# Optimization experiments

Measured on AMD Instinct MI355X. Metric: run time of the kernel, lower is better.

## Reference

```python
"""Hybrid bidirectional encoder trunk: DEPTH layers, each = adaLN-modulated pre-RMSNorm parallel-mixer sub-layer
(differential attention with rotary || bidirectional S5 diagonal state space + GLU, merged by per-channel sigmoid gates,
one output projection) followed by an adaLN-modulated pre-RMSNorm ConvFFN sub-layer; final RMSNorm.

Inputs:  x (BATCH, SEQ, D_MODEL) float32, c (BATCH, D_MODEL) float32 conditioning vector, plus per-layer parameters
         stacked along a leading DEPTH axis.
Output:  (BATCH, SEQ, D_MODEL)
"""
import math
import jax, jax.numpy as jnp
from jax import lax

D_MODEL = 1024
BATCH = 8
SEQ = 4096
DEPTH = 2

N_HEADS = 8
HEAD_DIM = 64
ROPE_THETA = 10000.0
Q_BLOCK = 128
SSM_WIDTH = 512
SSM_GROUP = 16
SSM_GROUPS = SSM_WIDTH // SSM_GROUP
SSM_STATE = 64
DT_MIN = 1e-3
DT_MAX = 1e-1
D_FF = 2816
CONV_WIDTH = 3
EPS = 1e-6
SUBLN_EPS = 1e-5

QK_WIDTH = 2 * N_HEADS * HEAD_DIM
V_WIDTH = N_HEADS * 2 * HEAD_DIM
SPLIT_IDX = [QK_WIDTH, 2 * QK_WIDTH, 2 * QK_WIDTH + V_WIDTH,
             2 * QK_WIDTH + V_WIDTH + SSM_WIDTH, 2 * QK_WIDTH + V_WIDTH + SSM_WIDTH + D_MODEL]
IN_WIDTH = 2 * QK_WIDTH + V_WIDTH + SSM_WIDTH + 2 * D_MODEL


def rmsnorm(x, w, eps=EPS):
    xf = x.astype(jnp.float32)
    y = xf * lax.rsqrt(jnp.mean(xf * xf, axis=-1, keepdims=True) + eps)
    return (y * w.astype(jnp.float32)).astype(x.dtype)


def rope_tables(seq):
    half = HEAD_DIM // 2
    inv_freq = ROPE_THETA ** (-jnp.arange(0, half, dtype=jnp.float32) / half)
    ang = jnp.arange(seq, dtype=jnp.float32)[:, None] * inv_freq[None, :]
    return jnp.cos(ang)[:, None, :], jnp.sin(ang)[:, None, :]


def apply_rope(x, cos, sin):
    half = HEAD_DIM // 2
    x1, x2 = x[..., :half], x[..., half:]
    out = jnp.concatenate([x1 * cos - x2 * sin, x2 * cos + x1 * sin], axis=-1)
    return out.astype(x.dtype)


def diff_attention(q, k, v, lam, sub_w, lambda_init):
    B, S = q.shape[0], q.shape[1]
    nb = S // Q_BLOCK
    scale = 1.0 / math.sqrt(HEAD_DIM)
    qb = q.reshape(B, nb, Q_BLOCK, 2 * N_HEADS, HEAD_DIM).transpose(1, 0, 2, 3, 4)

    def attend_block(qblk):
        s = jnp.einsum('bqhd,bkhd->bhqk', qblk, k).astype(jnp.float32) * scale
        p = jax.nn.softmax(s, axis=-1).reshape(B, N_HEADS, 2, Q_BLOCK, S)
        a = p[:, :, 0] - lam * p[:, :, 1]
        return jnp.einsum('bhqk,bkhe->bqhe', a.astype(v.dtype), v)

    o = lax.map(attend_block, qb)
    o = o.transpose(1, 0, 2, 3, 4).reshape(B, S, N_HEADS, 2 * HEAD_DIM)
    o = rmsnorm(o, sub_w, SUBLN_EPS) * (1.0 - lambda_init)
    return o.reshape(B, S, V_WIDTH)


def s5_direction(u, lam_re, lam_im, log_dt, b_re, b_im, c_re, c_im, reverse):
    S = u.shape[0]
    lam_re = lam_re.astype(jnp.float32)
    lam_im = lam_im.astype(jnp.float32)
    dt = jnp.exp(log_dt.astype(jnp.float32))[:, None]
    mag = jnp.exp(lam_re * dt)
    ang = lam_im * dt
    abar_re = mag * jnp.cos(ang)
    abar_im = mag * jnp.sin(ang)
    den = lam_re * lam_re + lam_im * lam_im
    nr = abar_re - 1.0
    ni = abar_im
    f_re = (nr * lam_re + ni * lam_im) / den
    f_im = (ni * lam_re - nr * lam_im) / den
    b_re = b_re.astype(jnp.float32)
    b_im = b_im.astype(jnp.float32)
    bb_re = f_re[..., None] * b_re - f_im[..., None] * b_im
    bb_im = f_re[..., None] * b_im + f_im[..., None] * b_re
    bu_re = jnp.einsum('sbgn,gpn->sbgp', u, bb_re)
    bu_im = jnp.einsum('sbgn,gpn->sbgp', u, bb_im)
    G, P = abar_re.shape
    a_re = jnp.broadcast_to(abar_re[None, None], (S, 1, G, P))
    a_im = jnp.broadcast_to(abar_im[None, None], (S, 1, G, P))

    def combine(e1, e2):
        a1r, a1i, b1r, b1i = e1
        a2r, a2i, b2r, b2i = e2
        return (a2r * a1r - a2i * a1i,
                a2r * a1i + a2i * a1r,
                a2r * b1r - a2i * b1i + b2r,
                a2r * b1i + a2i * b1r + b2i)

    _, _, xr, xi = lax.associative_scan(combine, (a_re, a_im, bu_re, bu_im), axis=0, reverse=reverse)
    return (jnp.einsum('sbgp,gnp->sbgn', xr, c_re.astype(jnp.float32))
            - jnp.einsum('sbgp,gnp->sbgn', xi, c_im.astype(jnp.float32)))


def bidirectional_s5(u, lam_re, lam_im, log_dt, b_re, b_im, c_re, c_im, d_skip):
    B, S, _ = u.shape
    us = u.astype(jnp.float32).transpose(1, 0, 2).reshape(S, B, SSM_GROUPS, SSM_GROUP)
    y_fwd = s5_direction(us, lam_re[0], lam_im[0], log_dt[0], b_re[0], b_im[0], c_re[0], c_im[0], False)
    y_bwd = s5_direction(us, lam_re[1], lam_im[1], log_dt[1], b_re[1], b_im[1], c_re[1], c_im[1], True)
    y = y_fwd + y_bwd + d_skip.astype(jnp.float32).reshape(SSM_GROUPS, SSM_GROUP) * us
    return y.reshape(S, B, SSM_WIDTH).transpose(1, 0, 2).astype(u.dtype)


def depthwise_conv_centred(x, w, b):
    xp = jnp.pad(x, ((0, 0), (1, 1), (0, 0)))
    return xp[:, :-2] * w[0] + xp[:, 1:-1] * w[1] + xp[:, 2:] * w[2] + b


def setup_inputs(seed: int = 0) -> dict:
    key = jax.random.key(seed)
    ks = jax.random.split(key, 32)
    f32 = jnp.float32
    L, G, P, N = DEPTH, SSM_GROUPS, SSM_STATE, SSM_GROUP

    def nrm(k, shape, scale):
        return jax.random.normal(k, shape, f32) * scale

    n_idx = jnp.arange(P, dtype=f32)
    lam_re = -0.5 + 0.01 * jax.random.normal(ks[14], (L, 2, G, P), f32)
    lam_im = math.pi * n_idx + 0.01 * jax.random.normal(ks[15], (L, 2, G, P), f32)
    log_dt = jax.random.uniform(ks[16], (L, 2, G), f32, math.log(DT_MIN), math.log(DT_MAX))
    inv_sqrt2 = 1.0 / math.sqrt(2.0)

    return {
        "x": nrm(ks[0], (BATCH, SEQ, D_MODEL), 1.0),
        "c": nrm(ks[1], (BATCH, D_MODEL), 1.0),
        "norm1_w": 1.0 + nrm(ks[2], (L, D_MODEL), 0.01),
        "norm2_w": 1.0 + nrm(ks[3], (L, D_MODEL), 0.01),
        "ada_w": nrm(ks[4], (L, D_MODEL, 6 * D_MODEL), D_MODEL ** -0.5),
        "ada_b": nrm(ks[5], (L, 6 * D_MODEL), 0.01),
        "w_in": nrm(ks[6], (L, D_MODEL, IN_WIDTH), D_MODEL ** -0.5),
        "lam_q1": nrm(ks[7], (L, HEAD_DIM), 0.1),
        "lam_k1": nrm(ks[8], (L, HEAD_DIM), 0.1),
        "lam_q2": nrm(ks[9], (L, HEAD_DIM), 0.1),
        "lam_k2": nrm(ks[10], (L, HEAD_DIM), 0.1),
        "subln_w": 1.0 + nrm(ks[11], (L, 2 * HEAD_DIM), 0.01),
        "w_attn_out": nrm(ks[12], (L, V_WIDTH, D_MODEL), V_WIDTH ** -0.5),
        "ssm_lam_re": lam_re,
        "ssm_lam_im": lam_im,
        "ssm_log_dt": log_dt,
        "ssm_b_re": nrm(ks[17], (L, 2, G, P, N), N ** -0.5 * inv_sqrt2),
        "ssm_b_im": nrm(ks[18], (L, 2, G, P, N), N ** -0.5 * inv_sqrt2),
        "ssm_c_re": nrm(ks[19], (L, 2, G, N, P), P ** -0.5 * inv_sqrt2),
        "ssm_c_im": nrm(ks[20], (L, 2, G, N, P), P ** -0.5 * inv_sqrt2),
        "ssm_d": nrm(ks[21], (L, SSM_WIDTH), 1.0),
        "w_glu_a": nrm(ks[22], (L, SSM_WIDTH, D_MODEL), SSM_WIDTH ** -0.5),
        "w_glu_b": nrm(ks[23], (L, SSM_WIDTH, D_MODEL), SSM_WIDTH ** -0.5),
        "w_out": nrm(ks[24], (L, D_MODEL, D_MODEL), D_MODEL ** -0.5),
        "w_up": nrm(ks[25], (L, D_MODEL, 2 * D_FF), D_MODEL ** -0.5),
        "conv_w": nrm(ks[26], (L, CONV_WIDTH, 2 * D_FF), CONV_WIDTH ** -0.5),
        "conv_b": nrm(ks[27], (L, 2 * D_FF), 0.01),
        "w_down": nrm(ks[28], (L, D_FF, D_MODEL), D_FF ** -0.5),
        "final_w": 1.0 + nrm(ks[29], (D_MODEL,), 0.01),
    }


def reference(x, c, norm1_w, norm2_w, ada_w, ada_b, w_in, lam_q1, lam_k1, lam_q2, lam_k2, subln_w,
              w_attn_out, ssm_lam_re, ssm_lam_im, ssm_log_dt, ssm_b_re, ssm_b_im, ssm_c_re, ssm_c_im,
              ssm_d, w_glu_a, w_glu_b, w_out, w_up, conv_w, conv_b, w_down, final_w):
    B, S, _ = x.shape
    cos, sin = rope_tables(S)
    c_act = jax.nn.silu(c)
    for l in range(DEPTH):
        lambda_init = 0.8 - 0.6 * math.exp(-0.3 * l)
        mod = c_act @ ada_w[l] + ada_b[l]
        shift1, scale1, gate1, shift2, scale2, gate2 = [m[:, None, :] for m in jnp.split(mod, 6, axis=-1)]

        h = rmsnorm(x, norm1_w[l]) * (1.0 + scale1) + shift1
        proj = h @ w_in[l]
        q, k, v, u, g_attn, g_ssm = jnp.split(proj, SPLIT_IDX, axis=-1)

        q = apply_rope(q.reshape(B, S, 2 * N_HEADS, HEAD_DIM), cos, sin)
        k = apply_rope(k.reshape(B, S, 2 * N_HEADS, HEAD_DIM), cos, sin)
        v = v.reshape(B, S, N_HEADS, 2 * HEAD_DIM)
        lam = (jnp.exp(jnp.sum(lam_q1[l] * lam_k1[l]).astype(jnp.float32))
               - jnp.exp(jnp.sum(lam_q2[l] * lam_k2[l]).astype(jnp.float32)) + lambda_init)
        o_attn = diff_attention(q, k, v, lam, subln_w[l], lambda_init) @ w_attn_out[l]

        y = bidirectional_s5(u, ssm_lam_re[l], ssm_lam_im[l], ssm_log_dt[l], ssm_b_re[l], ssm_b_im[l],
                             ssm_c_re[l], ssm_c_im[l], ssm_d[l])
        y = jax.nn.gelu(y)
        o_ssm = (y @ w_glu_a[l]) * jax.nn.sigmoid(y @ w_glu_b[l])

        merged = jax.nn.sigmoid(g_attn) * o_attn + jax.nn.sigmoid(g_ssm) * o_ssm
        x = x + gate1 * (merged @ w_out[l])

        h = rmsnorm(x, norm2_w[l]) * (1.0 + scale2) + shift2
        up = depthwise_conv_centred(h @ w_up[l], conv_w[l], conv_b[l])
        val, gt = jnp.split(up, 2, axis=-1)
        x = x + gate2 * ((jax.nn.silu(gt) * val) @ w_down[l])
    return rmsnorm(x, final_w)
```

## Files before the change

### kernel.hip

```cpp
#include <hip/hip_runtime.h>
#include <hip/hip_cooperative_groups.h>
#include <cstdio>
#include <cstdint>
namespace cg = cooperative_groups;

#define LAS __attribute__((address_space(3)))
typedef unsigned short bf16_t;
typedef short bf16x8 __attribute__((ext_vector_type(8)));
typedef short s16x4 __attribute__((ext_vector_type(4)));
typedef float f32x2 __attribute__((ext_vector_type(2)));
typedef float f32x4 __attribute__((ext_vector_type(4)));
typedef float f32x16 __attribute__((ext_vector_type(16)));
typedef unsigned u32x2 __attribute__((ext_vector_type(2)));
typedef unsigned u32x4 __attribute__((ext_vector_type(4)));

constexpr int NB = 8, SEQ = 4096, DM = 1024, T = NB * SEQ, DFF = 2816, NUP = 2 * DFF, NWAVES = 8, NTHR = 512;
constexpr int CH = 32, NCH = SEQ / CH, KX = 768;
constexpr size_t MiB = 1u << 20;
constexpr size_t WS_KMAX = 64 * 1024, WS_MOD = 1 * MiB, WS_ROPE = 2 * MiB, WS_PW = 3 * MiB, WS_BB = 5 * MiB, WS_KM = 6 * MiB;
constexpr size_t WS_WQKVU = 8 * MiB, WS_WG = 15 * MiB, WS_WAO = 19 * MiB, WS_WGLU = 21 * MiB, WS_WOUT = 23 * MiB, WS_WUP = 25 * MiB, WS_WDOWN = 36 * MiB;
constexpr size_t WS_TMAT = 42 * MiB, WS_EMAT = 66 * MiB, WS_XN = 74 * MiB;
constexpr size_t WS_Q = 138 * MiB, WS_K = 202 * MiB, WS_V = 266 * MiB, WS_UEXT = 330 * MiB, WS_XLOC = 378 * MiB, WS_SCR = 410 * MiB;
constexpr size_t WS_UP = 138 * MiB, WS_ACT = 314 * MiB, WS_END = 490 * MiB;
constexpr int LDS_BYTES = 147456;

struct Params {
    const float* in[29];
    float* out;
    unsigned char* ws;
};
enum { I_X = 0, I_C, I_N1W, I_N2W, I_ADAW, I_ADAB, I_WIN, I_LQ1, I_LK1, I_LQ2, I_LK2, I_SUBW, I_WAO, I_SLRE, I_SLIM, I_SLDT, I_SBRE, I_SBIM, I_SCRE, I_SCIM, I_SD,
       I_WGA, I_WGB, I_WOUT, I_WUP, I_CONVW, I_CONVB, I_WDOWN, I_FINW };

__device__ __forceinline__ unsigned cvt_pk_bf16(float lo, float hi) { unsigned r; asm volatile("v_cvt_pk_bf16_f32 %0, %1, %2" : "=v"(r) : "v"(lo), "v"(hi)); return r; }
__device__ __forceinline__ float bf_lo(unsigned w) { return __uint_as_float(w << 16); }
__device__ __forceinline__ float bf_hi(unsigned w) { return __uint_as_float(w & 0xffff0000u); }
__device__ __forceinline__ float sigmoidf_(float x) { return 1.0f / (1.0f + __expf(-x)); }
__device__ __forceinline__ float gelu_tanh(float x) { const float z = 0.7978845608028654f * (x + 0.044715f * x * x * x); return x / (1.0f + __expf(-2.0f * z)); }
__device__ __forceinline__ float shfl_xor_l(float v, int x, int lane) { return __uint_as_float((unsigned)__builtin_amdgcn_ds_bpermute((lane ^ x) << 2, (int)__float_as_uint(v))); }
__device__ __forceinline__ float wave_sum(float v, int lane) {
#pragma unroll
    for (int o = 1; o < 64; o <<= 1) v += shfl_xor_l(v, o, lane);
    return v;
}

namespace pg8 {
constexpr int BM = 256, BK = 64, HALF = 128, HTB = HALF * BK * 2, NXCD = 8, WGM = 8;
__host__ __device__ __forceinline__ int lds_byte(int r, int c) { const int st = (r >> 4) * 2 + (c >> 5), rr = r & 15, cc = c & 31, ob = rr * 64 + cc * 2; return st * 1024 + (ob ^ (((ob >> 9) & 1) << 5)); }
__host__ __device__ __forceinline__ void stage_rc(int b, int& R, int& C) { const int st = b / 1024, sb = b % 1024, swz = sb ^ (((sb >> 9) & 1) << 5); R = (st >> 1) * 16 + swz / 64; C = (st & 1) * 32 + (swz % 64) / 2; }

struct Unit { int pm, pn, grp; };
struct Gemm { const bf16_t* A; const bf16_t* Bt; int lda, ldb, K, nM, nN, ngrp; };
struct Order {
    int nM, nN, ngrp, nwg, G, c;
    __device__ void init(const Gemm& g, int G_, int c_) { nM = g.nM; nN = g.nN; ngrp = g.ngrp; nwg = nM * nN * ngrp; G = G_; c = c_; }
    __device__ bool next(int i, Unit& u) const {
        const long L = (long)i * G + c; if (L >= nwg) return false;
        if (ngrp == 1) {
            int wgid = (int)L; { const int q = nwg / NXCD, r = nwg % NXCD, xcd = wgid % NXCD, off = wgid / NXCD; wgid = (xcd < r ? xcd * (q + 1) : r * (q + 1) + (xcd - r) * q) + off; }
            const int nig = WGM * nN, gid = wgid / nig, fm = gid * WGM, gsz = (nM - fm) < WGM ? (nM - fm) : WGM;
            u.pm = fm + ((wgid % nig) % gsz); u.pn = (wgid % nig) / gsz; u.grp = 0;
        } else {
            const int per = nM * nN; const int w = (int)(L % per); u.grp = (int)(L / per); u.pm = w % nM; u.pn = w / nM;
        }
        return true;
    }
};

struct Epi {
    int mode, layer;
    bf16_t *Q, *Kb, *Vb, *Uext, *Y, *UPh;
    float* xloc; const float* rope; const float* gate; const float* base; float* xout;
    __device__ __forceinline__ void operator()(const f32x4 (&acc)[2][2][4][2], const Unit& u, int wr, int wc, int fr, int fq) const {
        const int colt = u.pn * BM;
#pragma unroll
        for (int ai = 0; ai < 2; ++ai)
#pragma unroll
            for (int m = 0; m < 4; ++m) {
                const int rl = ai * HALF + wr * 64 + m * 16 + fr;
                const int row = u.pm * BM + rl;
#pragma unroll
                for (int bj = 0; bj < 2; ++bj)
#pragma unroll
                    for (int n = 0; n < 2; ++n) {
                        const int cl = bj * HALF + wc * 32 + n * 16 + fq * 4;
                        const f32x4 v = acc[ai][bj][m][n];
                        if (mode == 1) {
                            if (colt < 2048) {
                                bf16_t* dst = colt < 1024 ? Q : Kb; const int cc = (colt & 1023) + cl; const int s = row & (SEQ - 1); const int i = (cc & 63) >> 1;
                                const f32x4 cs = *(const f32x4*)(rope + ((size_t)s * 32 + i) * 2);
                                const float o0 = v[0] * cs[0] - v[1] * cs[1], o1 = v[1] * cs[0] + v[0] * cs[1], o2 = v[2] * cs[2] - v[3] * cs[3], o3 = v[3] * cs[2] + v[2] * cs[3];
                                u32x2 w; w.x = cvt_pk_bf16(o0, o1); w.y = cvt_pk_bf16(o2, o3); *(u32x2*)(dst + (size_t)row * DM + cc) = w;
                            } else if (colt < 3072) {
                                u32x2 w; w.x = cvt_pk_bf16(v[0], v[1]); w.y = cvt_pk_bf16(v[2], v[3]); *(u32x2*)(Vb + (size_t)row * DM + (colt - 2048) + cl) = w;
                            } else {
                                const int uc = colt - 3072 + cl, g = uc >> 4, ni = uc & 15; const int b = row >> 12, s = row & (SEQ - 1), ch = s >> 5, sl = s & 31;
                                u32x2 w; w.x = cvt_pk_bf16(v[0], v[1]); w.y = cvt_pk_bf16(v[2], v[3]);
                                *(u32x2*)(Uext + ((size_t)(g * (NB * NCH) + b * NCH + ch)) * KX + sl * 16 + ni) = w;
                            }
                        } else if (mode == 2) {
                            *(f32x4*)(xloc + ((size_t)(u.grp * (NB * NCH) + row)) * 256 + cl) = v;
                        } else if (mode == 3) {
                            const int b = row >> 7, ch = row & 127; const int nn = colt + cl, t = nn >> 4, no = nn & 15; const size_t tok = (size_t)b * SEQ + ch * CH + t;
                            u32x2 w; w.x = cvt_pk_bf16(gelu_tanh(v[0]), gelu_tanh(v[1])); w.y = cvt_pk_bf16(gelu_tanh(v[2]), gelu_tanh(v[3]));
                            *(u32x2*)(Y + tok * 512 + u.grp * 16 + no) = w;
                        } else if (mode == 4) {
                            bf16_t* dst = colt < 1024 ? Kb : Vb; const int cc = (colt & 1023) + cl;
                            u32x2 w; w.x = cvt_pk_bf16(sigmoidf_(v[0]), sigmoidf_(v[1])); w.y = cvt_pk_bf16(sigmoidf_(v[2]), sigmoidf_(v[3])); *(u32x2*)(dst + (size_t)row * DM + cc) = w;
                        } else if (mode == 5) {
                            if (n == 0) {
                                const f32x4 bv = acc[ai][bj][m][1]; const int cc = u.pn * 128 + bj * 64 + wc * 16 + fq * 4; bf16_t* p = Vb + (size_t)row * DM + cc;
                                const u32x2 sg = *(const u32x2*)p;
                                u32x2 w; w.x = cvt_pk_bf16(v[0] * sigmoidf_(bv[0]) * bf_lo(sg.x), v[1] * sigmoidf_(bv[1]) * bf_hi(sg.x));
                                w.y = cvt_pk_bf16(v[2] * sigmoidf_(bv[2]) * bf_lo(sg.y), v[3] * sigmoidf_(bv[3]) * bf_hi(sg.y)); *(u32x2*)p = w;
                            }
                        } else if (mode == 6) {
                            const int cc = colt + cl; bf16_t* p = Kb + (size_t)row * DM + cc; const u32x2 sg = *(const u32x2*)p; const u32x2 os = *(const u32x2*)(Vb + (size_t)row * DM + cc);
                            u32x2 w; w.x = cvt_pk_bf16(bf_lo(sg.x) * v[0] + bf_lo(os.x), bf_hi(sg.x) * v[1] + bf_hi(os.x)); w.y = cvt_pk_bf16(bf_lo(sg.y) * v[2] + bf_lo(os.y), bf_hi(sg.y) * v[3] + bf_hi(os.y));
                            *(u32x2*)p = w;
                        } else if (mode == 7) {
                            const int cc = colt + cl; const int b = row >> 12; const f32x4 gt = *(const f32x4*)(gate + (size_t)b * 6144 + cc); const size_t off = (size_t)row * DM + cc;
                            const f32x4 bs = *(const f32x4*)(base + off); *(f32x4*)(xout + off) = bs + gt * v;
                        } else {
                            u32x2 w; w.x = cvt_pk_bf16(v[0], v[1]); w.y = cvt_pk_bf16(v[2], v[3]); *(u32x2*)(UPh + (size_t)row * NUP + colt + cl) = w;
                        }
                    }
            }
    }
};

__device__ __forceinline__ void gemm_phase(LAS unsigned char* lds, const Gemm g, const Order& S, const Epi& E) {
    int tid = threadIdx.x; asm volatile("" : "+v"(tid));
    const int wid = __builtin_amdgcn_readfirstlane(tid >> 6), lane = tid & 63, wr = wid >> 2, wc = wid & 3, fr = lane & 15, fq = lane >> 4;
    const int K = g.K, nt = K / BK;
    unsigned voffA[2], voffB[2];
#pragma unroll
    for (int i = 0; i < 2; ++i) { int R, C; stage_rc(tid * 16 + i * 8192, R, C); voffA[i] = (unsigned)(R * g.lda + C) * 2u; voffB[i] = (unsigned)(R * g.ldb + C) * 2u; }
    const size_t kstep = (size_t)(BK * 2);
    const size_t hstepA = (size_t)HALF * g.lda * 2, hstepB = (size_t)HALF * g.ldb * 2;
    const size_t tstepA = 2 * hstepA, tstepB = 2 * hstepB;
    const unsigned ldsw = (unsigned)wid * 1024u;
    const int aoff = lds_byte(wr * 64 + fr, fq * 8), boff = lds_byte(wc * 32 + fr, fq * 8);
#define PG8_SA(b, h) (((b) * 2 + (h)) * HTB)
#define PG8_SB(b, h) ((4 + (b) * 2 + (h)) * HTB)
#define PG8_STAGE(bufoff, gbase, voff) do { _Pragma("unroll") for (int _i = 0; _i < 2; ++_i) \
        __builtin_amdgcn_global_load_lds((const unsigned*)((const char*)(gbase) + (voff)[_i]), (LAS unsigned*)(lds + (bufoff) + ldsw + _i * 8192), 16, 0, 0); } while (0)
#define PG8_LDA(dst, b, h) do { _Pragma("unroll") for (int m = 0; m < 4; ++m) _Pragma("unroll") for (int k = 0; k < 2; ++k) dst[m][k] = *(const LAS bf16x8*)(lds + PG8_SA(b, h) + aoff + m * 2048 + k * 1024); } while (0)
#define PG8_LDB(dst, b, h) do { _Pragma("unroll") for (int n = 0; n < 2; ++n) _Pragma("unroll") for (int k = 0; k < 2; ++k) dst[n][k] = *(const LAS bf16x8*)(lds + PG8_SB(b, h) + boff + n * 2048 + k * 1024); } while (0)
#define PG8_MMA(ai, bj, At, Bt) do { __builtin_amdgcn_s_setprio(1); _Pragma("unroll") for (int m = 0; m < 4; ++m) _Pragma("unroll") for (int n = 0; n < 2; ++n) _Pragma("unroll") for (int k = 0; k < 2; ++k) \
        acc[ai][bj][m][n] = __builtin_amdgcn_mfma_f32_16x16x32_bf16(Bt[n][k], At[m][k], acc[ai][bj][m][n], 0, 0, 0); __builtin_amdgcn_s_setprio(0); } while (0)
#define PG8_WAIT_V(n) asm volatile("s_waitcnt vmcnt(" #n ")" ::: "memory")
#define PG8_WAIT_L(n) asm volatile("s_waitcnt lgkmcnt(" #n ")" ::: "memory")
#define PG8_BAR __builtin_amdgcn_s_barrier()
#define PG8_SCHED __builtin_amdgcn_sched_barrier(0)
    Unit cur, nxt; int ui = 0;
    if (!S.next(0, cur)) return;
    f32x4 acc[2][2][4][2];
#pragma unroll
    for (int a = 0; a < 2; ++a)
#pragma unroll
// ... 209 lines not shown
                for (int r4 = 0; r4 < 4; ++r4) { const f32x4 o1 = *(const f32x4*)(sp + d0 * 16 + r4 * 4);
#pragma unroll
                    for (int q = 0; q < 4; ++q) { const int r = 4 * r4 + q; const float v = o1[q] - lam * (o[d0][r] * rli[r]); o[d0][r] = v; ss[r] += v * v; } }
#pragma unroll
            for (int r = 0; r < 16; ++r) {
#pragma unroll
                for (int x = 1; x < 32; x <<= 1) ss[r] += shfl_xor_l(ss[r], x, lane2);
                ss[r] = rsqrtf(ss[r] * (1.0f / 128.0f) + 1e-5f) * onem; }
            bf16_t* Ow = O + (rowbase + (size_t)qb * 256 + wid2 * QBLK + 4 * hib) * LD + h * 128 + r32b;
#pragma unroll
            for (int d0 = 0; d0 < 4; ++d0) { const float sw = subw[d0 * 32 + r32b];
#pragma unroll
                for (int r = 0; r < 16; ++r) { const unsigned w = cvt_pk_bf16(o[d0][r] * ss[r] * sw, 0.f); Ow[(size_t)((r & 3) + 8 * (r >> 2)) * LD + d0 * 32] = (bf16_t)(w & 0xffffu); } }
        }
    }
}
#undef SBAR
}

__device__ __forceinline__ void transpose_item(const float* W, const float* W2, int K, int ldw, int coff, int sel, int ndst, bf16_t* WT, LAS float* scr, int item, int lane) {
    const int nblk = ndst / 32, kb = item / nblk, nb = item % nblk, k0 = 64 * kb, n0 = 32 * nb;
    const int nd = n0 + (lane & 31); int sc = nd + coff; const float* Wp = W;
    if (sel == 1 && nd < 2048) { const int j = nd & 63; sc = (nd & ~63) + (j & 1) * 32 + (j >> 1); }
    if (sel == 2) { sc = (nd >> 5) * 16 + (nd & 15); if ((nd >> 4) & 1) Wp = W2; }
#pragma unroll 8
    for (int i = 0; i < 32; ++i) { const int kk = 2 * i + (lane >> 5); scr[kk * 33 + (lane & 31)] = Wp[(size_t)(k0 + kk) * ldw + sc]; }
    asm volatile("s_waitcnt lgkmcnt(0)" ::: "memory");
    const int c = lane & 7;
#pragma unroll
    for (int j = 0; j < 4; ++j) { const int n = (lane >> 3) + 8 * j; const LAS float* s = scr + (8 * c) * 33 + n;
        u32x4 o; o.x = cvt_pk_bf16(s[0 * 33], s[1 * 33]); o.y = cvt_pk_bf16(s[2 * 33], s[3 * 33]); o.z = cvt_pk_bf16(s[4 * 33], s[5 * 33]); o.w = cvt_pk_bf16(s[6 * 33], s[7 * 33]);
        *(u32x4*)(WT + (size_t)(n0 + n) * K + k0 + 8 * c) = o; }
    asm volatile("s_waitcnt lgkmcnt(0)" ::: "memory");
}

__device__ __forceinline__ void norm_rows(const float* xin, const float* nw, const float* mod_l, int mod_off, bf16_t* XN, float* fout, int gw, int NGW, int lane) {
    for (int m0 = gw; m0 < T; m0 += 2 * NGW) {
        const int m1 = m0 + NGW;
        const bool has1 = m1 < T; const int m1c = has1 ? m1 : m0;
        const f32x4* x0 = (const f32x4*)(xin + (size_t)m0 * DM) + lane; const f32x4* x1 = (const f32x4*)(xin + (size_t)m1c * DM) + lane;
        f32x4 v[2][4]; float s0 = 0.f, s1 = 0.f;
#pragma unroll
        for (int j = 0; j < 4; ++j) { v[0][j] = x0[64 * j]; v[1][j] = x1[64 * j]; }
#pragma unroll
        for (int j = 0; j < 4; ++j) { s0 += (v[0][j][0] * v[0][j][0] + v[0][j][1] * v[0][j][1]) + (v[0][j][2] * v[0][j][2] + v[0][j][3] * v[0][j][3]);
                                      s1 += (v[1][j][0] * v[1][j][0] + v[1][j][1] * v[1][j][1]) + (v[1][j][2] * v[1][j][2] + v[1][j][3] * v[1][j][3]); }
        const float r0 = rsqrtf(wave_sum(s0, lane) * (1.0f / DM) + 1e-6f), r1 = rsqrtf(wave_sum(s1, lane) * (1.0f / DM) + 1e-6f);
// ... 70 lines not shown
    extern __shared__ __attribute__((aligned(16))) unsigned char lds_raw[];
    cg::grid_group grid = cg::this_grid();
    LAS unsigned char* lds = (LAS unsigned char*)lds_raw;
    const int G0 = gridDim.x, bx0 = blockIdx.x;
    float* xo = P.out;
    { unsigned* bw = (unsigned*)P.ws; if (bx0 == 0) for (int i = threadIdx.x; i < XCD_BAR_WORDS; i += NTHR) __hip_atomic_store(bw + i, 0u, __ATOMIC_RELAXED, __HIP_MEMORY_SCOPE_AGENT);
      if (threadIdx.x < 2) ((volatile LAS unsigned*)(lds + LDS_BYTES - 64))[threadIdx.x] = 0u; }
    __threadfence();
    grid.sync();
    XcdBarrier xbar; xbar.bar = (unsigned*)P.ws; xbar.x = xb_xcc_id(); xbar.st = (volatile LAS unsigned*)(lds + LDS_BYTES - 64);
    if (threadIdx.x == 0) (void)xb_add(&xbar.bar[XB_XCNT(xbar.x)], 1u);
#define GRID_BAR() xcd_barrier(xbar)
#define PH_INIT unsigned char* ws = P.ws; int tid = threadIdx.x; int L = l; int G = G0, bx = bx0; asm volatile("" : "+s"(ws), "+s"(L), "+s"(G), "+s"(bx)); asm volatile("" : "+v"(tid)); \
    const int vcu = (G % 8 == 0) ? (bx % 8) * (G / 8) + bx / 8 : bx; const int NGW = G * NWAVES; const long NGT = (long)G * NTHR; (void)NGW; (void)NGT; \
    const int lane = tid & 63, wave = __builtin_amdgcn_readfirstlane(tid >> 6); const int gw = vcu * NWAVES + wave; const long gtid = (long)vcu * NTHR + tid; (void)lane; (void)gw; (void)gtid; \
    float* MOD = (float*)(ws + WS_MOD); float* ROPE = (float*)(ws + WS_ROPE); f32x2* PW = (f32x2*)(ws + WS_PW); f32x2* BB = (f32x2*)(ws + WS_BB); float* KM = (float*)(ws + WS_KM); \
    bf16_t* WQKVU = (bf16_t*)(ws + WS_WQKVU); bf16_t* WG = (bf16_t*)(ws + WS_WG); bf16_t* WAO = (bf16_t*)(ws + WS_WAO); bf16_t* WGLU = (bf16_t*)(ws + WS_WGLU); \
    bf16_t* WOUT = (bf16_t*)(ws + WS_WOUT); bf16_t* WUP = (bf16_t*)(ws + WS_WUP); bf16_t* WDOWN = (bf16_t*)(ws + WS_WDOWN); \
    bf16_t* TMAT = (bf16_t*)(ws + WS_TMAT); bf16_t* EMAT = (bf16_t*)(ws + WS_EMAT); bf16_t* XN = (bf16_t*)(ws + WS_XN); \
    bf16_t* QB = (bf16_t*)(ws + WS_Q); bf16_t* KB = (bf16_t*)(ws + WS_K); bf16_t* VB = (bf16_t*)(ws + WS_V); bf16_t* UEXT = (bf16_t*)(ws + WS_UEXT); \
    float* XLOC = (float*)(ws + WS_XLOC); bf16_t* YB = (bf16_t*)(ws + WS_XLOC); float* SCR = (float*)(ws + WS_SCR); \
    bf16_t* UPH = (bf16_t*)(ws + WS_UP); bf16_t* ACT = (bf16_t*)(ws + WS_ACT); \
    (void)MOD; (void)ROPE; (void)PW; (void)BB; (void)KM; (void)WQKVU; (void)WG; (void)WAO; (void)WGLU; (void)WOUT; (void)WUP; (void)WDOWN; (void)TMAT; (void)EMAT; (void)XN; (void)QB; (void)KB; (void)VB; (void)UEXT; (void)XLOC; (void)YB; (void)SCR; (void)UPH; (void)ACT
#define MAKE_E pg8::Epi E{}; E.layer = L; E.Q = QB; E.Kb = KB; E.Vb = VB; E.Uext = UEXT; E.Y = YB; E.UPh = UPH; E.xloc = XLOC; E.rope = ROPE; E.xout = xo

#define RUN_GEMM(A_, Bt_, lda_, ldb_, K_, nM_, nN_, ngrp_, epi_) do { pg8::Gemm g_{A_, Bt_, lda_, ldb_, K_, nM_, nN_, ngrp_}; pg8::Order S_; S_.init(g_, G, bx); pg8::gemm_phase(lds, g_, S_, epi_); } while (0)

#pragma unroll 1
    for (int l = 0; l < 2; ++l) {
        const float lambda_init = (l == 0) ? 0.2f : 0.35550906759f;
        {
            PH_INIT;
            LAS float* scr = (LAS float*)(lds + wave * 16384);
            const int I1 = 16 * 112, I2 = 16 * 64, I3 = 16 * 32, I4 = 8 * 64, I5 = 16 * 32, I6 = 16 * 176, I7 = 44 * 32, NI = I1 + I2 + I3 + I4 + I5 + I6 + I7;
            const float* win = P.in[I_WIN] + (size_t)L * DM * 5632;
            for (int it = gw; it < NI; it += NGW) {
                int r = it;
                if (r < I1) { transpose_item(win, nullptr, 1024, 5632, 0, 1, 3584, WQKVU, scr, r, lane); continue; } r -= I1;
                if (r < I2) { transpose_item(win, nullptr, 1024, 5632, 3584, 0, 2048, WG, scr, r, lane); continue; } r -= I2;
                if (r < I3) { transpose_item(P.in[I_WAO] + (size_t)L * DM * DM, nullptr, 1024, 1024, 0, 0, 1024, WAO, scr, r, lane); continue; } r -= I3;
                if (r < I4) { transpose_item(P.in[I_WGA] + (size_t)L * 512 * DM, P.in[I_WGB] + (size_t)L * 512 * DM, 512, 1024, 0, 2, 2048, WGLU, scr, r, lane); continue; } r -= I4;
                if (r < I5) { transpose_item(P.in[I_WOUT] + (size_t)L * DM * DM, nullptr, 1024, 1024, 0, 0, 1024, WOUT, scr, r, lane); continue; } r -= I5;
                if (r < I6) { transpose_item(P.in[I_WUP] + (size_t)L * DM * NUP, nullptr, 1024, NUP, 0, 0, NUP, WUP, scr, r, lane); continue; } r -= I6;
                transpose_item(P.in[I_WDOWN] + (size_t)L * DFF * DM, nullptr, DFF, 1024, 0, 0, 1024, WDOWN, scr, r, lane);
            }
            for (long i = gtid; i < 2 * 32 * 33 * 64; i += NGT) {
                const int p = (int)(i & 63); const int tau = (int)((i >> 6) % 33); const int dg = (int)(i / (64 * 33));
// ... 56 lines not shown
                float o[8];
#pragma unroll
                for (int q = 0; q < 8; ++q) { const f32x2 bv = bb[q]; o[q] = ri == 0 ? (w.x * bv.x - w.y * bv.y) : (w.x * bv.y + w.y * bv.x); }
                u32x4 ov; ov.x = cvt_pk_bf16(o[0], o[1]); ov.y = cvt_pk_bf16(o[2], o[3]); ov.z = cvt_pk_bf16(o[4], o[5]); ov.w = cvt_pk_bf16(o[6], o[7]);
                *(u32x4*)(EMAT + ((size_t)g * 256 + n) * 512 + k8 * 8) = ov;
            }
            for (long i = gtid; i < 32 * 512 * 32; i += NGT) {
                const int c8 = (int)(i & 31), n = (int)((i >> 5) & 511), g = (int)(i >> 14); const int t = n >> 4, no = n & 15; const int dir = c8 >> 4, ri = (c8 >> 3) & 1, p0 = (c8 & 7) * 8;
                const int e = dir == 0 ? (t + 1) : (CH - t); const f32x2* pw = PW + ((size_t)(dir * 32 + g) * 33 + e) * 64 + p0;
                const float* cre = P.in[I_SCRE] + ((((size_t)L * 2 + dir) * 32 + g) * 16 + no) * 64 + p0; const float* cim = P.in[I_SCIM] + ((((size_t)L * 2 + dir) * 32 + g) * 16 + no) * 64 + p0;
                float o[8];
#pragma unroll
                for (int q = 0; q < 8; ++q) { const f32x2 w = pw[q]; const float cr = cre[q], ci = cim[q]; o[q] = ri == 0 ? (cr * w.x - ci * w.y) : -(cr * w.y + ci * w.x); }
                u32x4 ov; ov.x = cvt_pk_bf16(o[0], o[1]); ov.y = cvt_pk_bf16(o[2], o[3]); ov.z = cvt_pk_bf16(o[4], o[5]); ov.w = cvt_pk_bf16(o[6], o[7]);
                *(u32x4*)(TMAT + ((size_t)g * 512 + n) * KX + 512 + c8 * 8) = ov;
            }
        }
        GRID_BAR();
        { PH_INIT; MAKE_E; E.mode = 1; RUN_GEMM(XN, WQKVU, 1024, 1024, 1024, 128, 14, 1, E); }
        GRID_BAR();
        { PH_INIT; MAKE_E; E.mode = 2; RUN_GEMM(UEXT, EMAT, KX, 512, 512, 4, 1, 32, E); }
        {
            PH_INIT;
            const float* dsk = P.in[I_SD] + L * 512;
            { LAS float* red = (LAS float*)lds; unsigned* kmx = (unsigned*)(ws + WS_KMAX);
              for (int blk = vcu; blk < T / 128; blk += G) {
                  float mx = 0.f;
#pragma unroll 4
                  for (int k = 0; k < 16; ++k) { const int m = blk * 128 + wave * 16 + k; const u32x4* kp = (const u32x4*)(KB + (size_t)m * DM + lane * 16); const u32x4 a = kp[0], b2 = kp[1]; float ss = 0.f;
#pragma unroll
                      for (int q = 0; q < 4; ++q) { ss += bf_lo(a[q]) * bf_lo(a[q]) + bf_hi(a[q]) * bf_hi(a[q]) + bf_lo(b2[q]) * bf_lo(b2[q]) + bf_hi(b2[q]) * bf_hi(b2[q]); }
                      ss += shfl_xor_l(ss, 1, lane); ss += shfl_xor_l(ss, 2, lane); mx = fmaxf(mx, ss); }
                  __syncthreads();
                  if ((lane & 3) == 0) red[wave * 16 + (lane >> 2)] = mx;
                  __syncthreads();
                  if (tid < 16) { float m2 = red[tid];
#pragma unroll
                      for (int w = 1; w < NWAVES; ++w) m2 = fmaxf(m2, red[w * 16 + tid]);
                      __hip_atomic_fetch_max(kmx + (blk >> 5) * 16 + tid, __float_as_uint(m2), __ATOMIC_RELAXED, __HIP_MEMORY_SCOPE_AGENT); }
              }
              __syncthreads(); }
            for (long i = gtid; i < 32 * 512 * 64; i += NGT) {
                const int k8 = (int)(i & 63), n = (int)((i >> 6) & 511), g = (int)(i >> 15); const int t = n >> 4, no = n & 15, s = k8 >> 1, ni0 = (k8 & 1) * 8;
                float o[8];
                if (t != s) { const int dir = t > s ? 0 : 1, tau = t > s ? t - s : s - t; const float* km = KM + ((((size_t)(dir * 32 + g)) * 32 + tau) * 16 + no) * 16 + ni0;
#pragma unroll
                    for (int q = 0; q < 8; ++q) o[q] = km[q];
                } else { const float* k0 = KM + (((size_t)(g) * 32) * 16 + no) * 16 + ni0; const float* k1 = KM + (((size_t)(32 + g) * 32) * 16 + no) * 16 + ni0;
#pragma unroll
                    for (int q = 0; q < 8; ++q) o[q] = k0[q] + k1[q] + ((ni0 + q) == no ? dsk[g * 16 + no] : 0.f);
                }
                u32x4 ov; ov.x = cvt_pk_bf16(o[0], o[1]); ov.y = cvt_pk_bf16(o[2], o[3]); ov.z = cvt_pk_bf16(o[4], o[5]); ov.w = cvt_pk_bf16(o[6], o[7]);
                *(u32x4*)(TMAT + ((size_t)g * 512 + n) * KX + k8 * 8) = ov;
            }
        }
        GRID_BAR();
        {
            PH_INIT;
            const long i = gtid;
            if (i < 32 * NB * 2 * 64) {
                const int p = (int)(i & 63), dir = (int)((i >> 6) & 1), b = (int)((i >> 7) & 7), g = (int)(i >> 10);
                const f32x2 al = PW[((size_t)(dir * 32 + g) * 33 + CH) * 64 + p];
                float xr = 0.f, xi = 0.f;
                const float* xl = XLOC + ((size_t)g * (NB * NCH) + b * NCH) * 256 + dir * 128 + p;
                bf16_t* ue = UEXT + ((size_t)g * (NB * NCH) + b * NCH) * KX + 512 + dir * 128 + p;
#pragma unroll 1
                for (int cb0 = 0; cb0 < NCH; cb0 += 16) {
                    float lr[16], li[16];
#pragma unroll
                    for (int q = 0; q < 16; ++q) { const int c = dir == 0 ? cb0 + q : NCH - 1 - cb0 - q; lr[q] = xl[(size_t)c * 256]; li[q] = xl[(size_t)c * 256 + 64]; }
#pragma unroll
                    for (int q = 0; q < 16; ++q) { const int c = dir == 0 ? cb0 + q : NCH - 1 - cb0 - q;
                        ue[(size_t)c * KX] = (bf16_t)(cvt_pk_bf16(xr, 0.f) & 0xffffu); ue[(size_t)c * KX + 64] = (bf16_t)(cvt_pk_bf16(xi, 0.f) & 0xffffu);
                        const float nr = al.x * xr - al.y * xi + lr[q], nim = al.x * xi + al.y * xr + li[q]; xr = nr; xi = nim; }
                }
            }
        }
        GRID_BAR();
        {
            PH_INIT;
            float s1 = wave_sum(P.in[I_LQ1][L * 64 + lane] * P.in[I_LK1][L * 64 + lane], lane), s2 = wave_sum(P.in[I_LQ2][L * 64 + lane] * P.in[I_LK2][L * 64 + lane], lane);
            const float lam = expf(s1) - expf(s2) + lambda_init;
            for (int i = 0; i < 4; ++i) { const int u = i * G + vcu; if (u >= 1024) break; const int bh = u >> 4, qb = u & 15;
                att::attn_unit(bh >> 3, bh & 7, qb, QB, KB, VB, QB, SCR + (size_t)bx * 32768, (const unsigned*)(ws + WS_KMAX), lam, 1.0f - lambda_init, P.in[I_SUBW] + L * 128, (char*)lds_raw); }
            __syncthreads();
        }
        { PH_INIT; MAKE_E; E.mode = 3; RUN_GEMM(UEXT, TMAT, KX, KX, KX, 4, 2, 32, E); }
        GRID_BAR();
        { PH_INIT; MAKE_E; E.mode = 4; RUN_GEMM(XN, WG, 1024, 1024, 1024, 128, 8, 1, E); }
        GRID_BAR();
        { PH_INIT; MAKE_E; E.mode = 5; RUN_GEMM(YB, WGLU, 512, 512, 512, 128, 8, 1, E); }
        GRID_BAR();
        { PH_INIT; MAKE_E; E.mode = 6; RUN_GEMM(QB, WAO, 1024, 1024, 1024, 128, 4, 1, E); }
        GRID_BAR();
        { PH_INIT; MAKE_E; E.mode = 7; E.gate = MOD + (size_t)L * NB * 6144 + 2048; E.base = (L == 0) ? P.in[I_X] : xo; RUN_GEMM(KB, WOUT, 1024, 1024, 1024, 128, 4, 1, E); }
        GRID_BAR();
        {
            PH_INIT;
            const float* nw = P.in[I_N2W] + L * DM;
            norm_rows(xo, nw, MOD + (size_t)L * NB * 6144, 3072, XN, nullptr, gw, NGW, lane);
        }
        GRID_BAR();
#pragma unroll 1
        for (int hf = 0; hf < 2; ++hf) {
            { PH_INIT; MAKE_E; E.mode = 8; RUN_GEMM(XN + (size_t)hf * 16384 * DM, WUP, 1024, 1024, 1024, 64, 22, 1, E); }
            GRID_BAR();
            {
                PH_INIT;
                const float* cw = P.in[I_CONVW] + (size_t)L * 3 * NUP; const float* cb = P.in[I_CONVB] + (size_t)L * NUP;
                for (long it = gtid; it < 2048L * 352; it += NGT) {
                    const int rb = (int)(it / 352), jc = (int)(it % 352), j = jc * 8, r0 = rb * 8;
                    const u32x4 z4 = (u32x4){0u, 0u, 0u, 0u};
                    u32x4 rv[10], rg[10];
// ... 64 lines not shown
```

Before: 5.819 ms.

## Widen GEMM epilogue stores, decouple GLU output, and remove two grid barriers

The GEMM epilogue now writes 8 contiguous bf16 values per store. To make that possible, B rows are loaded with a perm32 row permutation and the GLU weight interleave is changed so the gate and value columns pair up within each fragment. The GLU output goes to a new OS buffer instead of being multiplied into the SSM gate in place, so the gate GEMM (mode 4) and the GLU GEMM (mode 5) can run without a barrier between them. The mode-6 epilogue then applies the gating itself. The inter-chunk SSM scan moves into the phase just before the kmax pass, run by 128 blocks behind an acquire fence, which removes another grid barrier. The cost is extra workspace and more reads in the mode-6 epilogue.

```diff
diff --git a/kernel.hip b/kernel.hip
--- a/kernel.hip
+++ b/kernel.hip
@@ -21,7 +21,8 @@
 constexpr size_t WS_WQKVU = 8 * MiB, WS_WG = 15 * MiB, WS_WAO = 19 * MiB, WS_WGLU = 21 * MiB, WS_WOUT = 23 * MiB, WS_WUP = 25 * MiB, WS_WDOWN = 36 * MiB;
 constexpr size_t WS_TMAT = 42 * MiB, WS_EMAT = 66 * MiB, WS_XN = 74 * MiB;
 constexpr size_t WS_Q = 138 * MiB, WS_K = 202 * MiB, WS_V = 266 * MiB, WS_UEXT = 330 * MiB, WS_XLOC = 378 * MiB, WS_SCR = 410 * MiB;
-constexpr size_t WS_UP = 138 * MiB, WS_ACT = 314 * MiB, WS_END = 490 * MiB;
+constexpr size_t WS_OS = 442 * MiB;
+constexpr size_t WS_UP = 138 * MiB, WS_ACT = 314 * MiB, WS_END = 506 * MiB;
 constexpr int LDS_BYTES = 147456;
 
 struct Params {
@@ -49,6 +50,7 @@
 __host__ __device__ __forceinline__ int lds_byte(int r, int c) { const int st = (r >> 4) * 2 + (c >> 5), rr = r & 15, cc = c & 31, ob = rr * 64 + cc * 2; return st * 1024 + (ob ^ (((ob >> 9) & 1) << 5)); }
 __host__ __device__ __forceinline__ void stage_rc(int b, int& R, int& C) { const int st = b / 1024, sb = b % 1024, swz = sb ^ (((sb >> 9) & 1) << 5); R = (st >> 1) * 16 + swz / 64; C = (st & 1) * 32 + (swz % 64) / 2; }
 
+__host__ __device__ __forceinline__ int perm32(int rho) { const int n = rho >> 4, i = rho & 15; return 8 * (i >> 2) + 4 * n + (i & 3); }
 struct Unit { int pm, pn, grp; };
 struct Gemm { const bf16_t* A; const bf16_t* Bt; int lda, ldb, K, nM, nN, ngrp; };
 struct Order {
@@ -69,8 +71,9 @@
 
 struct Epi {
     int mode, layer;
-    bf16_t *Q, *Kb, *Vb, *Uext, *Y, *UPh;
+    bf16_t *Q, *Kb, *Vb, *Uext, *Y, *UPh, *OS;
     float* xloc; const float* rope; const float* gate; const float* base; float* xout;
+    static __device__ __forceinline__ u32x4 pack8(const f32x4 a, const f32x4 b) { u32x4 w; w.x = cvt_pk_bf16(a[0], a[1]); w.y = cvt_pk_bf16(a[2], a[3]); w.z = cvt_pk_bf16(b[0], b[1]); w.w = cvt_pk_bf16(b[2], b[3]); return w; }
     __device__ __forceinline__ void operator()(const f32x4 (&acc)[2][2][4][2], const Unit& u, int wr, int wc, int fr, int fq) const {
         const int colt = u.pn * BM;
 #pragma unroll
@@ -80,51 +83,48 @@
                 const int rl = ai * HALF + wr * 64 + m * 16 + fr;
                 const int row = u.pm * BM + rl;
 #pragma unroll
-                for (int bj = 0; bj < 2; ++bj)
-#pragma unroll
-                    for (int n = 0; n < 2; ++n) {
-                        const int cl = bj * HALF + wc * 32 + n * 16 + fq * 4;
-                        const f32x4 v = acc[ai][bj][m][n];
-                        if (mode == 1) {
-                            if (colt < 2048) {
-                                bf16_t* dst = colt < 1024 ? Q : Kb; const int cc = (colt & 1023) + cl; const int s = row & (SEQ - 1); const int i = (cc & 63) >> 1;
-                                const f32x4 cs = *(const f32x4*)(rope + ((size_t)s * 32 + i) * 2);
-                                const float o0 = v[0] * cs[0] - v[1] * cs[1], o1 = v[1] * cs[0] + v[0] * cs[1], o2 = v[2] * cs[2] - v[3] * cs[3], o3 = v[3] * cs[2] + v[2] * cs[3];
-                                u32x2 w; w.x = cvt_pk_bf16(o0, o1); w.y = cvt_pk_bf16(o2, o3); *(u32x2*)(dst + (size_t)row * DM + cc) = w;
-                            } else if (colt < 3072) {
-                                u32x2 w; w.x = cvt_pk_bf16(v[0], v[1]); w.y = cvt_pk_bf16(v[2], v[3]); *(u32x2*)(Vb + (size_t)row * DM + (colt - 2048) + cl) = w;
-                            } else {
-                                const int uc = colt - 3072 + cl, g = uc >> 4, ni = uc & 15; const int b = row >> 12, s = row & (SEQ - 1), ch = s >> 5, sl = s & 31;
-                                u32x2 w; w.x = cvt_pk_bf16(v[0], v[1]); w.y = cvt_pk_bf16(v[2], v[3]);
-                                *(u32x2*)(Uext + ((size_t)(g * (NB * NCH) + b * NCH + ch)) * KX + sl * 16 + ni) = w;
-                            }
-                        } else if (mode == 2) {
-                            *(f32x4*)(xloc + ((size_t)(u.grp * (NB * NCH) + row)) * 256 + cl) = v;
-                        } else if (mode == 3) {
-                            const int b = row >> 7, ch = row & 127; const int nn = colt + cl, t = nn >> 4, no = nn & 15; const size_t tok = (size_t)b * SEQ + ch * CH + t;
-                            u32x2 w; w.x = cvt_pk_bf16(gelu_tanh(v[0]), gelu_tanh(v[1])); w.y = cvt_pk_bf16(gelu_tanh(v[2]), gelu_tanh(v[3]));
-                            *(u32x2*)(Y + tok * 512 + u.grp * 16 + no) = w;
-                        } else if (mode == 4) {
-                            bf16_t* dst = colt < 1024 ? Kb : Vb; const int cc = (colt & 1023) + cl;
-                            u32x2 w; w.x = cvt_pk_bf16(sigmoidf_(v[0]), sigmoidf_(v[1])); w.y = cvt_pk_bf16(sigmoidf_(v[2]), sigmoidf_(v[3])); *(u32x2*)(dst + (size_t)row * DM + cc) = w;
-                        } else if (mode == 5) {
-                            if (n == 0) {
-                                const f32x4 bv = acc[ai][bj][m][1]; const int cc = u.pn * 128 + bj * 64 + wc * 16 + fq * 4; bf16_t* p = Vb + (size_t)row * DM + cc;
-                                const u32x2 sg = *(const u32x2*)p;
-                                u32x2 w; w.x = cvt_pk_bf16(v[0] * sigmoidf_(bv[0]) * bf_lo(sg.x), v[1] * sigmoidf_(bv[1]) * bf_hi(sg.x));
-                                w.y = cvt_pk_bf16(v[2] * sigmoidf_(bv[2]) * bf_lo(sg.y), v[3] * sigmoidf_(bv[3]) * bf_hi(sg.y)); *(u32x2*)p = w;
-                            }
-                        } else if (mode == 6) {
-                            const int cc = colt + cl; bf16_t* p = Kb + (size_t)row * DM + cc; const u32x2 sg = *(const u32x2*)p; const u32x2 os = *(const u32x2*)(Vb + (size_t)row * DM + cc);
-                            u32x2 w; w.x = cvt_pk_bf16(bf_lo(sg.x) * v[0] + bf_lo(os.x), bf_hi(sg.x) * v[1] + bf_hi(os.x)); w.y = cvt_pk_bf16(bf_lo(sg.y) * v[2] + bf_lo(os.y), bf_hi(sg.y) * v[3] + bf_hi(os.y));
-                            *(u32x2*)p = w;
-                        } else if (mode == 7) {
-                            const int cc = colt + cl; const int b = row >> 12; const f32x4 gt = *(const f32x4*)(gate + (size_t)b * 6144 + cc); const size_t off = (size_t)row * DM + cc;
-                            const f32x4 bs = *(const f32x4*)(base + off); *(f32x4*)(xout + off) = bs + gt * v;
+                for (int bj = 0; bj < 2; ++bj) {
+                    const int cl = bj * HALF + wc * 32 + fq * 8;
+                    const f32x4 v0 = acc[ai][bj][m][0], v1 = acc[ai][bj][m][1];
+                    if (mode == 1) {
+                        if (colt < 2048) {
+                            bf16_t* dst = colt < 1024 ? Q : Kb; const int cc = (colt & 1023) + cl; const int s = row & (SEQ - 1); const int i = (cc & 63) >> 1;
+                            const f32x4 c0 = *(const f32x4*)(rope + ((size_t)s * 32 + i) * 2), c1 = *(const f32x4*)(rope + ((size_t)s * 32 + i) * 2 + 4);
+                            const f32x4 o0 = {v0[0] * c0[0] - v0[1] * c0[1], v0[1] * c0[0] + v0[0] * c0[1], v0[2] * c0[2] - v0[3] * c0[3], v0[3] * c0[2] + v0[2] * c0[3]};
+                            const f32x4 o1 = {v1[0] * c1[0] - v1[1] * c1[1], v1[1] * c1[0] + v1[0] * c1[1], v1[2] * c1[2] - v1[3] * c1[3], v1[3] * c1[2] + v1[2] * c1[3]};
+                            *(u32x4*)(dst + (size_t)row * DM + cc) = pack8(o0, o1);
+                        } else if (colt < 3072) {
+                            *(u32x4*)(Vb + (size_t)row * DM + (colt - 2048) + cl) = pack8(v0, v1);
                         } else {
-                            u32x2 w; w.x = cvt_pk_bf16(v[0], v[1]); w.y = cvt_pk_bf16(v[2], v[3]); *(u32x2*)(UPh + (size_t)row * NUP + colt + cl) = w;
+                            const int uc = colt - 3072 + cl, g = uc >> 4, ni = uc & 15; const int b = row >> 12, s = row & (SEQ - 1), ch = s >> 5, sl = s & 31;
+                            *(u32x4*)(Uext + ((size_t)(g * (NB * NCH) + b * NCH + ch)) * KX + sl * 16 + ni) = pack8(v0, v1);
                         }
+                    } else if (mode == 2) {
+                        float* p = xloc + ((size_t)(u.grp * (NB * NCH) + row)) * 256 + cl; *(f32x4*)p = v0; *(f32x4*)(p + 4) = v1;
+                    } else if (mode == 3) {
+                        const int b = row >> 7, ch = row & 127; const int nn = colt + cl, t = nn >> 4, no = nn & 15; const size_t tok = (size_t)b * SEQ + ch * CH + t;
+                        const f32x4 g0 = {gelu_tanh(v0[0]), gelu_tanh(v0[1]), gelu_tanh(v0[2]), gelu_tanh(v0[3])}, g1 = {gelu_tanh(v1[0]), gelu_tanh(v1[1]), gelu_tanh(v1[2]), gelu_tanh(v1[3])};
+                        *(u32x4*)(Y + tok * 512 + u.grp * 16 + no) = pack8(g0, g1);
+                    } else if (mode == 4) {
+                        bf16_t* dst = colt < 1024 ? Kb : Vb; const int cc = (colt & 1023) + cl;
+                        const f32x4 g0 = {sigmoidf_(v0[0]), sigmoidf_(v0[1]), sigmoidf_(v0[2]), sigmoidf_(v0[3])}, g1 = {sigmoidf_(v1[0]), sigmoidf_(v1[1]), sigmoidf_(v1[2]), sigmoidf_(v1[3])};
+                        *(u32x4*)(dst + (size_t)row * DM + cc) = pack8(g0, g1);
+                    } else if (mode == 5) {
+                        const int cc = u.pn * 128 + bj * 64 + wc * 16 + fq * 4;
+                        u32x2 w; w.x = cvt_pk_bf16(v0[0] * sigmoidf_(v1[0]), v0[1] * sigmoidf_(v1[1])); w.y = cvt_pk_bf16(v0[2] * sigmoidf_(v1[2]), v0[3] * sigmoidf_(v1[3]));
+                        *(u32x2*)(OS + (size_t)row * DM + cc) = w;
+                    } else if (mode == 6) {
+                        const int cc = colt + cl; bf16_t* p = Kb + (size_t)row * DM + cc; const u32x4 sg = *(const u32x4*)p; const u32x4 ss = *(const u32x4*)(Vb + (size_t)row * DM + cc); const u32x4 os = *(const u32x4*)(OS + (size_t)row * DM + cc);
+                        const f32x4 o0 = {bf_lo(sg.x) * v0[0] + bf_lo(ss.x) * bf_lo(os.x), bf_hi(sg.x) * v0[1] + bf_hi(ss.x) * bf_hi(os.x), bf_lo(sg.y) * v0[2] + bf_lo(ss.y) * bf_lo(os.y), bf_hi(sg.y) * v0[3] + bf_hi(ss.y) * bf_hi(os.y)};
+                        const f32x4 o1 = {bf_lo(sg.z) * v1[0] + bf_lo(ss.z) * bf_lo(os.z), bf_hi(sg.z) * v1[1] + bf_hi(ss.z) * bf_hi(os.z), bf_lo(sg.w) * v1[2] + bf_lo(ss.w) * bf_lo(os.w), bf_hi(sg.w) * v1[3] + bf_hi(ss.w) * bf_hi(os.w)};
+                        *(u32x4*)p = pack8(o0, o1);
+                    } else if (mode == 7) {
+                        const int cc = colt + cl; const int b = row >> 12; const float* gp = gate + (size_t)b * 6144 + cc; const f32x4 g0 = *(const f32x4*)gp, g1 = *(const f32x4*)(gp + 4); const size_t off = (size_t)row * DM + cc;
+                        const f32x4 b0 = *(const f32x4*)(base + off), b1 = *(const f32x4*)(base + off + 4); *(f32x4*)(xout + off) = b0 + g0 * v0; *(f32x4*)(xout + off + 4) = b1 + g1 * v1;
+                    } else {
+                        *(u32x4*)(UPh + (size_t)row * NUP + colt + cl) = pack8(v0, v1);
                     }
+                }
             }
     }
 };
@@ -135,7 +135,7 @@
     const int K = g.K, nt = K / BK;
     unsigned voffA[2], voffB[2];
 #pragma unroll
-    for (int i = 0; i < 2; ++i) { int R, C; stage_rc(tid * 16 + i * 8192, R, C); voffA[i] = (unsigned)(R * g.lda + C) * 2u; voffB[i] = (unsigned)(R * g.ldb + C) * 2u; }
+    for (int i = 0; i < 2; ++i) { int R, C; stage_rc(tid * 16 + i * 8192, R, C); const int Rb = (R & ~31) + perm32(R & 31); voffA[i] = (unsigned)(R * g.lda + C) * 2u; voffB[i] = (unsigned)(Rb * g.ldb + C) * 2u; }
     const size_t kstep = (size_t)(BK * 2);
     const size_t hstepA = (size_t)HALF * g.lda * 2, hstepB = (size_t)HALF * g.ldb * 2;
     const size_t tstepA = 2 * hstepA, tstepB = 2 * hstepB;
@@ -391,7 +391,7 @@
     const int nblk = ndst / 32, kb = item / nblk, nb = item % nblk, k0 = 64 * kb, n0 = 32 * nb;
     const int nd = n0 + (lane & 31); int sc = nd + coff; const float* Wp = W;
     if (sel == 1 && nd < 2048) { const int j = nd & 63; sc = (nd & ~63) + (j & 1) * 32 + (j >> 1); }
-    if (sel == 2) { sc = (nd >> 5) * 16 + (nd & 15); if ((nd >> 4) & 1) Wp = W2; }
+    if (sel == 2) { sc = (nd >> 3) * 4 + (nd & 3); if ((nd >> 2) & 1) Wp = W2; }
 #pragma unroll 8
     for (int i = 0; i < 32; ++i) { const int kk = 2 * i + (lane >> 5); scr[kk * 33 + (lane & 31)] = Wp[(size_t)(k0 + kk) * ldw + sc]; }
     asm volatile("s_waitcnt lgkmcnt(0)" ::: "memory");
@@ -508,7 +508,7 @@
     float* XLOC = (float*)(ws + WS_XLOC); bf16_t* YB = (bf16_t*)(ws + WS_XLOC); float* SCR = (float*)(ws + WS_SCR); \
     bf16_t* UPH = (bf16_t*)(ws + WS_UP); bf16_t* ACT = (bf16_t*)(ws + WS_ACT); \
     (void)MOD; (void)ROPE; (void)PW; (void)BB; (void)KM; (void)WQKVU; (void)WG; (void)WAO; (void)WGLU; (void)WOUT; (void)WUP; (void)WDOWN; (void)TMAT; (void)EMAT; (void)XN; (void)QB; (void)KB; (void)VB; (void)UEXT; (void)XLOC; (void)YB; (void)SCR; (void)UPH; (void)ACT
-#define MAKE_E pg8::Epi E{}; E.layer = L; E.Q = QB; E.Kb = KB; E.Vb = VB; E.Uext = UEXT; E.Y = YB; E.UPh = UPH; E.xloc = XLOC; E.rope = ROPE; E.xout = xo
+#define MAKE_E pg8::Epi E{}; E.layer = L; E.Q = QB; E.Kb = KB; E.Vb = VB; E.Uext = UEXT; E.Y = YB; E.UPh = UPH; E.OS = (bf16_t*)(ws + WS_OS); E.xloc = XLOC; E.rope = ROPE; E.xout = xo
 
 #define RUN_GEMM(A_, Bt_, lda_, ldb_, K_, nM_, nN_, ngrp_, epi_) do { pg8::Gemm g_{A_, Bt_, lda_, ldb_, K_, nM_, nN_, ngrp_}; pg8::Order S_; S_.init(g_, G, bx); pg8::gemm_phase(lds, g_, S_, epi_); } while (0)
 
@@ -611,6 +611,27 @@
         { PH_INIT; MAKE_E; E.mode = 2; RUN_GEMM(UEXT, EMAT, KX, 512, 512, 4, 1, 32, E); }
         {
             PH_INIT;
+            __builtin_amdgcn_fence(__ATOMIC_ACQUIRE, "agent");
+            if (bx < 128 && tid < 256) {
+                const int g = bx >> 2, pm = bx & 3; const int p = tid & 63, dir = (tid >> 6) & 1, b = 2 * pm + (tid >> 7);
+                const f32x2 al = PW[((size_t)(dir * 32 + g) * 33 + CH) * 64 + p];
+                float xr = 0.f, xi = 0.f;
+                const float* xl = XLOC + ((size_t)g * (NB * NCH) + b * NCH) * 256 + dir * 128 + p;
+                bf16_t* ue = UEXT + ((size_t)g * (NB * NCH) + b * NCH) * KX + 512 + dir * 128 + p;
+#pragma unroll 1
+                for (int cb0 = 0; cb0 < NCH; cb0 += 16) {
+                    float lr[16], li[16];
+#pragma unroll
+                    for (int q = 0; q < 16; ++q) { const int c = dir == 0 ? cb0 + q : NCH - 1 - cb0 - q; lr[q] = xl[(size_t)c * 256]; li[q] = xl[(size_t)c * 256 + 64]; }
+#pragma unroll
+                    for (int q = 0; q < 16; ++q) { const int c = dir == 0 ? cb0 + q : NCH - 1 - cb0 - q;
+                        ue[(size_t)c * KX] = (bf16_t)(cvt_pk_bf16(xr, 0.f) & 0xffffu); ue[(size_t)c * KX + 64] = (bf16_t)(cvt_pk_bf16(xi, 0.f) & 0xffffu);
+                        const float nr = al.x * xr - al.y * xi + lr[q], nim = al.x * xi + al.y * xr + li[q]; xr = nr; xi = nim; }
+                }
+            }
+        }
+        {
+            PH_INIT;
             const float* dsk = P.in[I_SD] + L * 512;
             { LAS float* red = (LAS float*)lds; unsigned* kmx = (unsigned*)(ws + WS_KMAX);
               for (int blk = vcu; blk < T / 128; blk += G) {
@@ -646,28 +667,6 @@
         GRID_BAR();
         {
             PH_INIT;
-            const long i = gtid;
-            if (i < 32 * NB * 2 * 64) {
-                const int p = (int)(i & 63), dir = (int)((i >> 6) & 1), b = (int)((i >> 7) & 7), g = (int)(i >> 10);
-                const f32x2 al = PW[((size_t)(dir * 32 + g) * 33 + CH) * 64 + p];
-                float xr = 0.f, xi = 0.f;
-                const float* xl = XLOC + ((size_t)g * (NB * NCH) + b * NCH) * 256 + dir * 128 + p;
-                bf16_t* ue = UEXT + ((size_t)g * (NB * NCH) + b * NCH) * KX + 512 + dir * 128 + p;
-#pragma unroll 1
-                for (int cb0 = 0; cb0 < NCH; cb0 += 16) {
-                    float lr[16], li[16];
-#pragma unroll
-                    for (int q = 0; q < 16; ++q) { const int c = dir == 0 ? cb0 + q : NCH - 1 - cb0 - q; lr[q] = xl[(size_t)c * 256]; li[q] = xl[(size_t)c * 256 + 64]; }
-#pragma unroll
-                    for (int q = 0; q < 16; ++q) { const int c = dir == 0 ? cb0 + q : NCH - 1 - cb0 - q;
-                        ue[(size_t)c * KX] = (bf16_t)(cvt_pk_bf16(xr, 0.f) & 0xffffu); ue[(size_t)c * KX + 64] = (bf16_t)(cvt_pk_bf16(xi, 0.f) & 0xffffu);
-                        const float nr = al.x * xr - al.y * xi + lr[q], nim = al.x * xi + al.y * xr + li[q]; xr = nr; xi = nim; }
-                }
-            }
-        }
-        GRID_BAR();
-        {
-            PH_INIT;
             float s1 = wave_sum(P.in[I_LQ1][L * 64 + lane] * P.in[I_LK1][L * 64 + lane], lane), s2 = wave_sum(P.in[I_LQ2][L * 64 + lane] * P.in[I_LK2][L * 64 + lane], lane);
             const float lam = expf(s1) - expf(s2) + lambda_init;
             for (int i = 0; i < 4; ++i) { const int u = i * G + vcu; if (u >= 1024) break; const int bh = u >> 4, qb = u & 15;
@@ -677,7 +676,6 @@
         { PH_INIT; MAKE_E; E.mode = 3; RUN_GEMM(UEXT, TMAT, KX, KX, KX, 4, 2, 32, E); }
         GRID_BAR();
         { PH_INIT; MAKE_E; E.mode = 4; RUN_GEMM(XN, WG, 1024, 1024, 1024, 128, 8, 1, E); }
-        GRID_BAR();
         { PH_INIT; MAKE_E; E.mode = 5; RUN_GEMM(YB, WGLU, 512, 512, 512, 128, 8, 1, E); }
         GRID_BAR();
         { PH_INIT; MAKE_E; E.mode = 6; RUN_GEMM(QB, WAO, 1024, 1024, 1024, 128, 4, 1, E); }
```

New measurement: 5.654 ms. -2.8%, faster.
